# Kernel tuning notes

Hardware: AMD Instinct MI355X
Metric: run time of the kernel (lower is better)

Reference implementation:

```python
import jax, jax.numpy as jnp
from jax import lax

D_MODEL = 1024
BATCH = 8
SEQ = 8192
DEPTH = 1

CTX_LEN = 256
GRID_W = 64
LRU_WIDTH = 512
LRU_HEADS = 8
LRU_HEAD_DIM = LRU_WIDTH // LRU_HEADS
LRU_CONV_W = 4
LRU_CONV_LEFT = 2
LRU_C = 8.0
MLA_HEADS = 8
QK_NOPE_DIM = 64
QK_ROPE_DIM = 32
QK_HEAD_DIM = QK_NOPE_DIM + QK_ROPE_DIM
V_HEAD_DIM = 64
Q_LORA_RANK = 256
KV_LORA_RANK = 128
MLA_WIDTH = MLA_HEADS * V_HEAD_DIM
MLA_SCALE = QK_HEAD_DIM ** -0.5
ROPE_PAIRS_PER_AXIS = QK_ROPE_DIM // 4
ROPE_BASE = 10000.0
Q_BLOCK = 128
MIX_WIDTH = LRU_WIDTH + MLA_WIDTH
OFF_GATE = LRU_WIDTH
OFF_CQ = 2 * LRU_WIDTH
OFF_CKV = OFF_CQ + Q_LORA_RANK
OFF_KR = OFF_CKV + KV_LORA_RANK
IN_PROJ_WIDTH = OFF_KR + QK_ROPE_DIM
D_FF = 2816
FFN_CONV_W = 3
FFN_CONV_LEFT = 1
N_MOD = 6
NORM_EPS = 1e-6


def rms_norm(x, g):
    xf = x.astype(jnp.float32)
    y = xf * lax.rsqrt(jnp.mean(xf * xf, axis=-1, keepdims=True) + NORM_EPS)
    return (y * g.astype(jnp.float32)).astype(x.dtype)


def modulate(h, shift, scale):
    return h * (1 + scale) + shift


def dwconv(x, w, b, left):
    k_width = w.shape[0]
    n = x.shape[1]
    xp = jnp.pad(x, ((0, 0), (left, k_width - 1 - left), (0, 0)))
    out = b
    for k in range(k_width):
        out = out + xp[:, k:k + n] * w[k]
    return out


def axial_rope_tables(n_tokens, dtype):
    rows = n_tokens // GRID_W
    row = jnp.repeat(jnp.arange(rows, dtype=jnp.float32), GRID_W)
    col = jnp.tile(jnp.arange(GRID_W, dtype=jnp.float32), rows)
    inv_freq = ROPE_BASE ** (-jnp.arange(ROPE_PAIRS_PER_AXIS, dtype=jnp.float32) / ROPE_PAIRS_PER_AXIS)
    ang = jnp.concatenate([row[:, None] * inv_freq, col[:, None] * inv_freq], axis=-1)
    return jnp.cos(ang).astype(dtype), jnp.sin(ang).astype(dtype)


def axial_rope(x, cos, sin):
    p = ROPE_PAIRS_PER_AXIS
    xr1, xr2, xc1, xc2 = jnp.split(x, 4, axis=-1)
    cr, cc = cos[..., :p], cos[..., p:]
    sr, sc = sin[..., :p], sin[..., p:]
    return jnp.concatenate([xr1 * cr - xr2 * sr, xr2 * cr + xr1 * sr,
                            xc1 * cc - xc2 * sc, xc2 * cc + xc1 * sc], axis=-1)


def split_in_proj(p):
    return (p[..., :OFF_GATE], p[..., OFF_GATE:OFF_CQ], p[..., OFF_CQ:OFF_CKV],
            p[..., OFF_CKV:OFF_KR], p[..., OFF_KR:IN_PROJ_WIDTH])


def rglru_coeffs(xc, w_a, b_a, w_x, b_x, lam):
    bsz, n, _ = xc.shape
    xh = xc.reshape(bsz, n, LRU_HEADS, LRU_HEAD_DIM)
    r = jax.nn.sigmoid(jnp.einsum('blhi,hij->blhj', xh, w_a).reshape(bsz, n, LRU_WIDTH) + b_a)
    i = jax.nn.sigmoid(jnp.einsum('blhi,hij->blhj', xh, w_x).reshape(bsz, n, LRU_WIDTH) + b_x)
    log_a = -LRU_C * r.astype(jnp.float32) * jax.nn.softplus(-lam.astype(jnp.float32))
    a = jnp.exp(log_a)
    u = jnp.sqrt(-jnp.expm1(2 * log_a)) * (i * xc).astype(jnp.float32)
    return a, u


def linear_scan(a, u, h0, reverse):
    if reverse:
        a, u = jnp.flip(a, 1), jnp.flip(u, 1)
    combine = lambda l, r: (l[0] * r[0], r[0] * l[1] + r[1])
    a_cum, u_cum = lax.associative_scan(combine, (a, u), axis=1)
    h = u_cum if h0 is None else a_cum * h0[:, None, :] + u_cum
    return jnp.flip(h, 1) if reverse else h


def mla_keys_values(ckv, kr, g_kv, w_ukv, cos, sin):
    bsz, n, _ = ckv.shape
    kv = (rms_norm(ckv, g_kv) @ w_ukv).reshape(bsz, n, MLA_HEADS, QK_NOPE_DIM + V_HEAD_DIM)
    k_nope, v = kv[..., :QK_NOPE_DIM], kv[..., QK_NOPE_DIM:]
    if cos is not None:
        kr = axial_rope(kr, cos, sin)
    k_rope = jnp.broadcast_to(kr[:, :, None, :], (bsz, n, MLA_HEADS, QK_ROPE_DIM))
    return jnp.concatenate([k_nope, k_rope], axis=-1), v


def mla_queries(cq, g_q, w_uq, cos, sin):
    bsz, n, _ = cq.shape
    q = (rms_norm(cq, g_q) @ w_uq).reshape(bsz, n, MLA_HEADS, QK_HEAD_DIM)
    q_nope, q_rope = q[..., :QK_NOPE_DIM], q[..., QK_NOPE_DIM:]
    if cos is not None:
        q_rope = axial_rope(q_rope, cos, sin)
    return jnp.concatenate([q_nope, q_rope], axis=-1)


def softmax_attention(q, k, v):
    s = jnp.einsum('bqhd,bkhd->bhqk', q, k).astype(jnp.float32) * MLA_SCALE
    p = jax.nn.softmax(s, axis=-1).astype(v.dtype)
    return jnp.einsum('bhqk,bkhd->bqhd', p, v)


def token_mixers(h_lat, h_ctx, cos, sin, w_in, lru_conv_w, lru_conv_b, lru_w_a, lru_b_a,
                 lru_w_x, lru_b_x, lru_lambda, mla_g_q, mla_w_uq, mla_g_kv, mla_w_ukv, w_out,
                 with_ctx_out):
    bsz, n_lat, _ = h_lat.shape
    n_ctx = h_ctx.shape[1]
    xr_l, gr_l, cq_l, ckv_l, kr_l = split_in_proj(h_lat @ w_in)
    xr_c, gr_c, cq_c, ckv_c, kr_c = split_in_proj(h_ctx @ w_in)

    xcv_l = dwconv(xr_l, lru_conv_w, lru_conv_b, LRU_CONV_LEFT)
    xcv_c = dwconv(xr_c, lru_conv_w, lru_conv_b, LRU_CONV_LEFT)
    lat_states, ctx_states = [], []
    for d, reverse in enumerate((False, True)):
        params_d = (lru_w_a[d], lru_b_a[d], lru_w_x[d], lru_b_x[d], lru_lambda[d])
        a_c, u_c = rglru_coeffs(xcv_c, *params_d)
        h_c = linear_scan(a_c, u_c, None, reverse)
        h0 = h_c[:, 0] if reverse else h_c[:, -1]
        a_l, u_l = rglru_coeffs(xcv_l, *params_d)
        lat_states.append(linear_scan(a_l, u_l, h0, reverse))
        ctx_states.append(h_c)
    y_lru_l = (lat_states[0] + lat_states[1]).astype(h_lat.dtype) * jax.nn.gelu(gr_l)

    k_c, v_c = mla_keys_values(ckv_c, kr_c, mla_g_kv, mla_w_ukv, None, None)
    k_l, v_l = mla_keys_values(ckv_l, kr_l, mla_g_kv, mla_w_ukv, cos, sin)
    q_l = mla_queries(cq_l, mla_g_q, mla_w_uq, cos[:, None], sin[:, None])
    k_all = jnp.concatenate([k_c, k_l], axis=1)
    v_all = jnp.concatenate([v_c, v_l], axis=1)
    n_blocks = n_lat // Q_BLOCK
    q_blocks = q_l.reshape(bsz, n_blocks, Q_BLOCK, MLA_HEADS, QK_HEAD_DIM).swapaxes(0, 1)
    o_blocks = lax.map(lambda qb: softmax_attention(qb, k_all, v_all), q_blocks)
    y_mla_l = o_blocks.swapaxes(0, 1).reshape(bsz, n_lat, MLA_WIDTH)
    y_lat = jnp.concatenate([y_lru_l, y_mla_l], axis=-1) @ w_out
    if not with_ctx_out:
        return y_lat, None

    y_lru_c = (ctx_states[0] + ctx_states[1]).astype(h_ctx.dtype) * jax.nn.gelu(gr_c)
    q_c = mla_queries(cq_c, mla_g_q, mla_w_uq, None, None)
    y_mla_c = softmax_attention(q_c, k_c, v_c).reshape(bsz, n_ctx, MLA_WIDTH)
    y_ctx = jnp.concatenate([y_lru_c, y_mla_c], axis=-1) @ w_out
    return y_lat, y_ctx


def conv_ffn(h, w_up, conv_w, conv_b, w_down):
    up = dwconv(h @ w_up, conv_w, conv_b, FFN_CONV_LEFT)
    u, g = up[..., :D_FF], up[..., D_FF:]
    return (jax.nn.silu(g) * u) @ w_down


def setup_inputs(seed: int = 0) -> dict:
    key = jax.random.key(seed)
    ks = jax.random.split(key, 32)
    L = DEPTH
    f32 = jnp.float32

    def nrm(k, shape, scale):
        return jax.random.normal(k, shape, f32) * scale

    def gain(k, shape):
        return 1.0 + 0.1 * jax.random.normal(k, shape, f32)

    a8 = jax.random.uniform(ks[17], (L, 2, LRU_WIDTH), f32, minval=0.9, maxval=0.999)
    a_base = a8 ** (1.0 / LRU_C)
    lam = jnp.log(a_base) - jnp.log1p(-a_base)
    return {
        "x": nrm(ks[0], (BATCH, SEQ, D_MODEL), 1.0),
        "c": nrm(ks[1], (BATCH, D_MODEL), 1.0),
        "ctx": nrm(ks[2], (BATCH, CTX_LEN, D_MODEL), 1.0),
        "c_ctx": nrm(ks[3], (D_MODEL,), 1.0),
        "w_mod": nrm(ks[4], (L, D_MODEL, N_MOD * D_MODEL), D_MODEL ** -0.5),
        "b_mod": nrm(ks[5], (L, N_MOD * D_MODEL), 0.02),
        "g_pre_mix": gain(ks[6], (L, D_MODEL)),
        "g_post_mix": gain(ks[7], (L, D_MODEL)),
        "g_pre_ffn": gain(ks[8], (L, D_MODEL)),
        "g_post_ffn": gain(ks[9], (L, D_MODEL)),
        "w_in": nrm(ks[10], (L, D_MODEL, IN_PROJ_WIDTH), D_MODEL ** -0.5),
        "lru_conv_w": nrm(ks[11], (L, LRU_CONV_W, LRU_WIDTH), LRU_CONV_W ** -0.5),
        "lru_conv_b": nrm(ks[12], (L, LRU_WIDTH), 0.02),
        "lru_w_a": nrm(ks[13], (L, 2, LRU_HEADS, LRU_HEAD_DIM, LRU_HEAD_DIM), LRU_HEAD_DIM ** -0.5),
        "lru_b_a": nrm(ks[14], (L, 2, LRU_WIDTH), 0.1),
        "lru_w_x": nrm(ks[15], (L, 2, LRU_HEADS, LRU_HEAD_DIM, LRU_HEAD_DIM), LRU_HEAD_DIM ** -0.5),
        "lru_b_x": nrm(ks[16], (L, 2, LRU_WIDTH), 0.1),
        "lru_lambda": lam,
        "mla_g_q": gain(ks[18], (L, Q_LORA_RANK)),
        "mla_w_uq": nrm(ks[19], (L, Q_LORA_RANK, MLA_HEADS * QK_HEAD_DIM), Q_LORA_RANK ** -0.5),
        "mla_g_kv": gain(ks[20], (L, KV_LORA_RANK)),
        "mla_w_ukv": nrm(ks[21], (L, KV_LORA_RANK, MLA_HEADS * (QK_NOPE_DIM + V_HEAD_DIM)), KV_LORA_RANK ** -0.5),
        "w_out": nrm(ks[22], (L, MIX_WIDTH, D_MODEL), MIX_WIDTH ** -0.5),
        "ffn_w_up": nrm(ks[23], (L, D_MODEL, 2 * D_FF), D_MODEL ** -0.5),
        "ffn_conv_w": nrm(ks[24], (L, FFN_CONV_W, 2 * D_FF), FFN_CONV_W ** -0.5),
        "ffn_conv_b": nrm(ks[25], (L, 2 * D_FF), 0.02),
        "ffn_w_down": nrm(ks[26], (L, D_FF, D_MODEL), D_FF ** -0.5),
    }


def reference(x, c, ctx, c_ctx, w_mod, b_mod, g_pre_mix, g_post_mix, g_pre_ffn, g_post_ffn,
              w_in, lru_conv_w, lru_conv_b, lru_w_a, lru_b_a, lru_w_x, lru_b_x, lru_lambda,
              mla_g_q, mla_w_uq, mla_g_kv, mla_w_ukv, w_out, ffn_w_up, ffn_conv_w, ffn_conv_b,
              ffn_w_down):
    n_lat = x.shape[1]
    cos, sin = axial_rope_tables(n_lat, x.dtype)
    xc = ctx
    for l in range(DEPTH):
        last = l == DEPTH - 1
        mod_l = jax.nn.silu(c) @ w_mod[l] + b_mod[l]
        mod_c = jax.nn.silu(c_ctx) @ w_mod[l] + b_mod[l]
        sh1, sc1, gt1, sh2, sc2, gt2 = jnp.split(mod_l[:, None, :], N_MOD, axis=-1)
        csh1, csc1, cgt1, csh2, csc2, cgt2 = jnp.split(mod_c, N_MOD, axis=-1)

        h_l = modulate(rms_norm(x, g_pre_mix[l]), sh1, sc1)
        h_c = modulate(rms_norm(xc, g_pre_mix[l]), csh1, csc1)
        y_l, y_c = token_mixers(h_l, h_c, cos, sin, w_in[l], lru_conv_w[l], lru_conv_b[l],
                                lru_w_a[l], lru_b_a[l], lru_w_x[l], lru_b_x[l], lru_lambda[l],
                                mla_g_q[l], mla_w_uq[l], mla_g_kv[l], mla_w_ukv[l], w_out[l],
                                not last)
        x = x + gt1 * rms_norm(y_l, g_post_mix[l])
        f_l = conv_ffn(modulate(rms_norm(x, g_pre_ffn[l]), sh2, sc2),
                       ffn_w_up[l], ffn_conv_w[l], ffn_conv_b[l], ffn_w_down[l])
        x = x + gt2 * rms_norm(f_l, g_post_ffn[l])

        if not last:
# ... rest of the reference not shown
```

## Files before the change

### kernel.hip

```cpp
#include <hip/hip_runtime.h>
#include <hip/hip_cooperative_groups.h>
#include <cstdio>
#include <cstdint>
namespace cg = cooperative_groups;
#ifndef MK_COOP
#define MK_COOP 1
#endif
namespace pg8 {
#define PG8_LAS __attribute__((address_space(3)))
typedef unsigned short bf16_t;
typedef short bf16x8 __attribute__((ext_vector_type(8)));
typedef float f32x4 __attribute__((ext_vector_type(4)));
typedef unsigned u32x4 __attribute__((ext_vector_type(4)));
constexpr int BM = 256, BK = 64, HALF = 128, HTB = HALF * BK * 2  , STAGE_BYTES = 8 * HTB, NXCD = 8, WGM = 8;

__host__ __device__ __forceinline__ int lds_byte(int r, int c) { const int st = (r >> 4) * 2 + (c >> 5), rr = r & 15, cc = c & 31, ob = rr * 64 + cc * 2; return st * 1024 + (ob ^ (((ob >> 9) & 1) << 5)); }
__host__ __device__ __forceinline__ void stage_rc(int b, int& R, int& C) { const int st = b / 1024, sb = b % 1024, swz = sb ^ (((sb >> 9) & 1) << 5); R = (st >> 1) * 16 + swz / 64; C = (st & 1) * 32 + (swz % 64) / 2; }
__host__ __device__ __forceinline__ int perm32(int rho) { const int n = rho >> 4, i = rho & 15; return 8 * (i >> 2) + 4 * n + (i & 3); }

struct Unit { int pm, pn; };
struct Gemm { const bf16_t* A; const bf16_t* Bt; int M, N, K, lda, ldb; };

struct StaticOrder {
    int nM, nN, nwg, G, c;
// ... 278 lines not shown
}
__device__ __forceinline__ void qpost_phase(const GAS bf16_t* __restrict__ QR, const GAS float* __restrict__ ssq, const GAS float* __restrict__ RT, GAS bf16_t* __restrict__ Q, int gtid, int NT) {
#pragma unroll 4
    for (int task = gtid; task < MLAT * 96; task += NT) {
        const int row = task / 96, c8 = task - row * 96, h = c8 / 12, dc = c8 - h * 12, b = row >> 13, s = row & 8191;
        const float sc = rsqrtf(ssq[row] * (1.f / 256.f) + EPS) * QSCALE;
        const u32x4 mine = *(const GAS u32x4*)(QR + (size_t)row * 768 + 8 * c8);
        float v[8];
#pragma unroll
        for (int j = 0; j < 4; ++j) { v[2 * j] = bflo(mine[j]) * sc; v[2 * j + 1] = bfhi(mine[j]) * sc; }
        if (dc >= 8) { const int fq = dc - 8; const u32x4 oth = *(const GAS u32x4*)(QR + (size_t)row * 768 + 8 * (c8 ^ 1));
            const GAS float* rt = RT + (fq < 2 ? (s >> 6) : (s & 63)) * 16;
#pragma unroll
            for (int j = 0; j < 8; ++j) { const float pt = ((j & 1) ? bfhi(oth[j >> 1]) : bflo(oth[j >> 1])) * sc, cs = rt[2 * j], sn = rt[2 * j + 1];
                v[j] = (fq & 1) ? v[j] * cs + pt * sn : v[j] * cs - pt * sn; } }
        u32x4 w; w.x = pk2(v[0], v[1]); w.y = pk2(v[2], v[3]); w.z = pk2(v[4], v[5]); w.w = pk2(v[6], v[7]);
        *(GAS u32x4*)(Q + ((size_t)((b * 8 + h) * SEQ + s)) * 96 + 8 * dc) = w;
    }
}
__device__ __forceinline__ void kvpost_phase(const GAS bf16_t* __restrict__ KVR, const GAS float* __restrict__ sskv, GAS bf16_t* __restrict__ Kb, GAS bf16_t* __restrict__ Vt, int gtid, int NT) {
#pragma unroll 4
    for (int task = gtid; task < MALL * 64; task += NT) {
        const int row = task >> 6, c = task & 63, h = c >> 3, dd = (c & 7) * 8; const bool lat = row < MLAT;
        const int b = lat ? (row >> 13) : ((row - MLAT) >> 8), pos = lat ? (CTX + (row & 8191)) : ((row - MLAT) & 255);
        const float rs = rsqrtf(sskv[row] * (1.f / 128.f) + EPS);
        const u32x4 mine = *(const GAS u32x4*)(KVR + (size_t)row * 1024 + h * 128 + dd);
        u32x4 w;
#pragma unroll
        for (int j = 0; j < 4; ++j) w[j] = pk2(bflo(mine[j]) * rs, bfhi(mine[j]) * rs);
        *(GAS u32x4*)(Kb + ((size_t)(b * 8 + h) * KVLEN + pos) * 96 + dd) = w;
    }
#pragma unroll 2
    for (int task = gtid; task < (MALL / 8) * 512; task += NT) {
        const int rg = task >> 9, hd = task & 511, h = hd >> 6, d = hd & 63, row0 = rg * 8; const bool lat = row0 < MLAT;
        const int b = lat ? (row0 >> 13) : ((row0 - MLAT) >> 8), pos0 = lat ? (CTX + (row0 & 8191)) : ((row0 - MLAT) & 255);
        float v[8];
#pragma unroll
        for (int i = 0; i < 8; ++i) v[i] = bf2f(KVR[(size_t)(row0 + i) * 1024 + h * 128 + 64 + d]) * rsqrtf(sskv[row0 + i] * (1.f / 128.f) + EPS);
        u32x4 w; w.x = pk2(v[0], v[1]); w.y = pk2(v[2], v[3]); w.z = pk2(v[4], v[5]); w.w = pk2(v[6], v[7]);
        *(GAS u32x4*)(Vt + ((size_t)((b * 8 + h) * 64 + d)) * KVLEN + pos0) = w;
    }
}
__device__ __forceinline__ void krope_phase(const GAS bf16_t* __restrict__ P, GAS bf16_t* __restrict__ Kb, const GAS float* __restrict__ RT, int gtid, int NT) {
#pragma unroll 2
    for (int task = gtid; task < MALL * 4; task += NT) {
        const int row = task >> 2, fq = task & 3; const bool lat = row < MLAT;
        const int b = lat ? (row >> 13) : ((row - MLAT) >> 8), s = row & 8191, pos = lat ? (CTX + s) : ((row - MLAT) & 255);
        const u32x4 mine = *(const GAS u32x4*)(P + (size_t)row * PW + 1408 + 8 * fq), oth = *(const GAS u32x4*)(P + (size_t)row * PW + 1408 + 8 * (fq ^ 1));
        float v[8], pt[8];
#pragma unroll
        for (int j = 0; j < 4; ++j) { v[2 * j] = bflo(mine[j]); v[2 * j + 1] = bfhi(mine[j]); pt[2 * j] = bflo(oth[j]); pt[2 * j + 1] = bfhi(oth[j]); }
        if (lat) { const GAS float* rt = RT + (fq < 2 ? (s >> 6) : (s & 63)) * 16;
#pragma unroll
            for (int j = 0; j < 8; ++j) { const float cs = rt[2 * j], sn = rt[2 * j + 1]; v[j] = (fq & 1) ? v[j] * cs + pt[j] * sn : v[j] * cs - pt[j] * sn; } }
        u32x4 w; w.x = pk2(v[0], v[1]); w.y = pk2(v[2], v[3]); w.z = pk2(v[4], v[5]); w.w = pk2(v[6], v[7]);
#pragma unroll
        for (int h = 0; h < 8; ++h) *(GAS u32x4*)(Kb + ((size_t)(b * 8 + h) * KVLEN + pos) * 96 + 64 + 8 * fq) = w;
    }
}
#define MFMA32(a, b, c) __builtin_amdgcn_mfma_f32_32x32x16_bf16((a), (b), (c), 0, 0, 0)
__device__ __forceinline__ void gates_phase(const GAS float* __restrict__ cw, const GAS float* __restrict__ cb, const GAS float* __restrict__ b_a, const GAS float* __restrict__ b_x, const GAS float* __restrict__ lam, LAS unsigned char* lds, const GAS bf16_t* __restrict__ P, const GAS bf16_t* __restrict__ Wg, GAS unsigned* __restrict__ LU, int wave, int lane) {
    LAS bf16_t* xs = (LAS bf16_t*)(lds + wave * 4608);
    const int r32 = lane & 31, hi = lane >> 5;
    for (int unit = blockIdx.x; unit < (MALL / 256) * 8; unit += gridDim.x) {
        const int pm = unit >> 3, h = unit & 7, m0 = pm * 256 + wave * 32;
        const int s0 = m0 < MLAT ? (m0 & ~8191) : (MLAT + ((m0 - MLAT) & ~255)), slen = m0 < MLAT ? SEQ : CTX;
        {
            const int tok = lane >> 1, m = m0 + tok;
#pragma unroll
            for (int c8 = 0; c8 < 4; ++c8) { const int ch = (lane & 1) * 32 + c8 * 8, gch = h * 64 + ch;
                float acc[8];
                { const f32x4 b0 = *(const GAS f32x4*)(cb + gch), b1 = *(const GAS f32x4*)(cb + gch + 4);
                  acc[0] = b0.x; acc[1] = b0.y; acc[2] = b0.z; acc[3] = b0.w; acc[4] = b1.x; acc[5] = b1.y; acc[6] = b1.z; acc[7] = b1.w; }
#pragma unroll
                for (int k = 0; k < 4; ++k) { const int mm = m + k - 2;
                    if (mm >= s0 && mm < s0 + slen) { const u32x4 xv = *(const GAS u32x4*)(P + (size_t)mm * PW + gch);
                        const f32x4 w0 = *(const GAS f32x4*)(cw + k * 512 + gch), w1 = *(const GAS f32x4*)(cw + k * 512 + gch + 4);
                        acc[0] += w0.x * bflo(xv.x); acc[1] += w0.y * bfhi(xv.x); acc[2] += w0.z * bflo(xv.y); acc[3] += w0.w * bfhi(xv.y);
                        acc[4] += w1.x * bflo(xv.z); acc[5] += w1.y * bfhi(xv.z); acc[6] += w1.z * bflo(xv.w); acc[7] += w1.w * bfhi(xv.w); } }
                u32x4 o; o.x = pk2(acc[0], acc[1]); o.y = pk2(acc[2], acc[3]); o.z = pk2(acc[4], acc[5]); o.w = pk2(acc[6], acc[7]);
                *(LAS u32x4*)(xs + tok * 72 + ch) = o; }
        }
        LDS_WAIT();
        bf16x8 afr[4];
#pragma unroll
        for (int ks = 0; ks < 4; ++ks) afr[ks] = *(const LAS bf16x8*)(xs + r32 * 72 + 16 * ks + 8 * hi);
#pragma unroll
        for (int jh = 0; jh < 2; ++jh) {
            f32x16 acc4[4];
#pragma unroll
            for (int q = 0; q < 4; ++q) {
#pragma unroll
                for (int i = 0; i < 16; ++i) acc4[q][i] = 0.f;
                const GAS bf16_t* wrow = Wg + (size_t)(h * 256 + (2 * q + jh) * 32 + r32) * 64 + 8 * hi;
#pragma unroll
                for (int ks = 0; ks < 4; ++ks) { const bf16x8 bfr = *(const GAS bf16x8*)(wrow + 16 * ks); acc4[q] = MFMA32(afr[ks], bfr, acc4[q]); }
            }
            const int ch = jh * 32 + r32, gch = h * 64 + ch;
            float ba[2], bx[2], sp[2];
#pragma unroll
            for (int d = 0; d < 2; ++d) { ba[d] = b_a[d * 512 + gch]; bx[d] = b_x[d * 512 + gch]; const float nl = -lam[d * 512 + gch];
                sp[d] = 8.f * 1.4426950408889634f * (nl > 20.f ? nl : log1pf(__expf(nl))); }
#pragma unroll
            for (int i = 0; i < 16; ++i) { const int row = crow(i, hi); const float xv = bf2f(xs[row * 72 + ch]);
#pragma unroll
                for (int d = 0; d < 2; ++d) { const float r = sigmoidf_(acc4[2 * d][i] + ba[d]), ig = sigmoidf_(acc4[2 * d + 1][i] + bx[d]);
                    const float la2 = -r * sp[d]; const float uu = __builtin_amdgcn_sqrtf(fmaxf(1.f - __builtin_amdgcn_exp2f(2.f * la2), 0.f)) * (ig * xv);
                    LU[((size_t)(m0 + row) * 2 + d) * 512 + gch] = pk2(la2, uu); } }
        }
        LDS_WAIT();
    }
}
__device__ __forceinline__ void scan_agg(const GAS unsigned* __restrict__ LU, GAS f32x2* __restrict__ AGG, int gw, int NGW, int lane) {
    for (int task = gw; task < NB * 2 * (NCH + 1) * 8; task += NGW) {
        const int cgp = task & 7, c = (task >> 3) % (NCH + 1), d = (task / (8 * (NCH + 1))) & 1, b = task / (16 * (NCH + 1));
        const int ch = cgp * 64 + lane, row0 = c < NCH ? b * SEQ + c * CHL : MLAT + b * CTX;
        float A = 1.f, U = 0.f;
#pragma unroll 16
        for (int t = 0; t < CHL; ++t) { const int tt = d ? CHL - 1 - t : t; const unsigned w = LU[((size_t)(row0 + tt) * 2 + d) * 512 + ch];
            const float av = __builtin_amdgcn_exp2f(bflo(w)); A *= av; U = av * U + bfhi(w); }
        AGG[(size_t)((b * 2 + d) * (NCH + 1) + c) * 512 + ch] = (f32x2){A, U};
    }
}
__device__ __forceinline__ float gelu_tanh(float x) { const float z = 0.7978845608028654f * (x + 0.044715f * x * x * x);
    return x * __builtin_amdgcn_rcpf(1.f + __builtin_amdgcn_exp2f(-2.8853900817779268f * z)); }
__device__ __forceinline__ void scan_final(const GAS unsigned* __restrict__ LU, const GAS f32x2* __restrict__ AGG, const GAS bf16_t* __restrict__ P, GAS bf16_t* __restrict__ A2, int gw, int NGW, int lane) {
    constexpr int BT = 16;
    for (int task = gw; task < NB * NCH * 8; task += NGW) {
        const int cgp = task & 7, c = (task >> 3) & (NCH - 1), b = task / (8 * NCH), ch = cgp * 64 + lane, row0 = b * SEQ + c * CHL;
        const GAS f32x2* ag0 = AGG + (size_t)((b * 2 + 0) * (NCH + 1)) * 512 + ch; const GAS f32x2* ag1 = AGG + (size_t)((b * 2 + 1) * (NCH + 1)) * 512 + ch;
        float hf = ag0[(size_t)NCH * 512].y;
        for (int cc = 0; cc < c; ++cc) { const f32x2 g = ag0[(size_t)cc * 512]; hf = g.x * hf + g.y; }
        float hb = ag1[(size_t)NCH * 512].y;
        for (int cc = NCH - 1; cc > c; --cc) { const f32x2 g = ag1[(size_t)cc * 512]; hb = g.x * hb + g.y; }
#pragma unroll 1
        for (int t0 = 0; t0 < CHL; t0 += BT) { unsigned w[BT];
#pragma unroll
            for (int i = 0; i < BT; ++i) w[i] = LU[((size_t)(row0 + t0 + i) * 2 + 0) * 512 + ch];
#pragma unroll
            for (int i = 0; i < BT; ++i) { hf = __builtin_amdgcn_exp2f(bflo(w[i])) * hf + bfhi(w[i]); A2[(size_t)(row0 + t0 + i) * DM + ch] = (bf16_t)f2bf(hf); } }
#pragma unroll 1
        for (int t0 = CHL - BT; t0 >= 0; t0 -= BT) { unsigned w[BT]; bf16_t f[BT], gr[BT];
#pragma unroll
            for (int i = 0; i < BT; ++i) { w[i] = LU[((size_t)(row0 + t0 + i) * 2 + 1) * 512 + ch]; f[i] = A2[(size_t)(row0 + t0 + i) * DM + ch]; gr[i] = P[(size_t)(row0 + t0 + i) * PW + 512 + ch]; }
#pragma unroll
            for (int i = BT - 1; i >= 0; --i) { hb = __builtin_amdgcn_exp2f(bflo(w[i])) * hb + bfhi(w[i]);
                A2[(size_t)(row0 + t0 + i) * DM + ch] = (bf16_t)f2bf((bf2f(f[i]) + hb) * gelu_tanh(bf2f(gr[i]))); } }
    }
}
constexpr int AT_KROW = 208, AT_VROW = 144;
constexpr float AT_THR = 8.f;
__device__ __forceinline__ unsigned cvtpk(float lo, float hi) { typedef float f2 __attribute__((ext_vector_type(2))); typedef __bf16 b2 __attribute__((ext_vector_type(2))); f2 v = {lo, hi}; b2 r = __builtin_convertvector(v, b2); return __builtin_bit_cast(unsigned, r); }
#define AT_SOFTMAX(P, M, L, O0, O1, PW0, PW1) do { \
        float mx_ = fmaxf(fmaxf(P[0], P[1]), fmaxf(P[2], P[3])); \
        _Pragma("unroll") for (int i_ = 4; i_ < 16; i_ += 4) mx_ = fmaxf(fmaxf(mx_, P[i_]), fmaxf(fmaxf(P[i_ + 1], P[i_ + 2]), P[i_ + 3])); \
        mx_ = fmaxf(mx_, __shfl_xor(mx_, 32)); \
        if (__any(mx_ > M + AT_THR)) { const float mn_ = fmaxf(M, mx_), al_ = __builtin_amdgcn_exp2f(M - mn_); M = mn_; L *= al_; \
            _Pragma("unroll") for (int i_ = 0; i_ < 16; ++i_) { O0[i_] *= al_; O1[i_] *= al_; } } \
        float s_ = 0.f; \
        _Pragma("unroll") for (int i_ = 0; i_ < 16; ++i_) { P[i_] = __builtin_amdgcn_exp2f(P[i_] - M); s_ += P[i_]; } \
        L += s_; \
        _Pragma("unroll") for (int j_ = 0; j_ < 4; ++j_) { PW0[j_] = cvtpk(P[2 * j_], P[2 * j_ + 1]); PW1[j_] = cvtpk(P[8 + 2 * j_], P[9 + 2 * j_]); } } while (0)
__device__ __forceinline__ void glds16(const GAS void* gsrc, unsigned lds_dst) {
    unsigned keep;
    asm volatile("s_mov_b32 %0, m0\n\ts_mov_b32 m0, %2\n\ts_nop 0\n\tglobal_load_lds_dwordx4 %1, off\n\ts_mov_b32 m0, %0" : "=&s"(keep) : "v"(gsrc), "s"(lds_dst) : "memory");
}
constexpr int AT_SLOT = 22 * 1024, AT_VOFF = 13 * 1024, AT_NP = 22;
__device__ __forceinline__ void attn_unit(LAS unsigned char* lds, const GAS bf16_t* __restrict__ Q, const GAS bf16_t* __restrict__ K, const GAS bf16_t* __restrict__ Vt, GAS bf16_t* __restrict__ A2, int b, int h, int qb, int tid, int wave, int lane) {
    const int r32 = lane & 31, hi = lane >> 5, q0 = qb * 512 + wave * 64;
    const GAS bf16_t* Qp = Q + ((size_t)((b * 8 + h) * SEQ + q0 + r32)) * 96 + 8 * hi;
    bf16x8 qa[6], qc[6];
#pragma unroll
    for (int d0 = 0; d0 < 6; ++d0) { qa[d0] = *(const GAS bf16x8*)(Qp + 16 * d0); qc[d0] = *(const GAS bf16x8*)(Qp + 32 * 96 + 16 * d0); }
    const GAS unsigned char* Kg = (const GAS unsigned char*)(K + (size_t)(b * 8 + h) * KVLEN * 96);
    const GAS unsigned char* Vg = (const GAS unsigned char*)(Vt + (size_t)(b * 8 + h) * 64 * KVLEN);
    const unsigned ldsb = (unsigned)(size_t)lds;
    const GAS unsigned char* src[3]; int stride[3]; unsigned dsto[3];
#pragma unroll
    for (int k = 0; k < 3; ++k) { int j = wave + 8 * k; if (j >= AT_NP) j -= 8; const int id = j * 64 + lane;
        if (j < 13) { const int row = id / 13; int col = id - row * 13; if (col == 12) col = 0; src[k] = Kg + row * 192 + col * 16; stride[k] = 12288; }
        else { const int idv = id - 832, d = idv / 9; int c = idv - d * 9; if (c == 8) c = 0; src[k] = Vg + ((size_t)d * KVLEN + c * 8) * 2; stride[k] = 128; }
        dsto[k] = ldsb + j * 1024; }
#define AT_ISSUE(t, slot) do { _Pragma("unroll") for (int k_ = 0; k_ < 3; ++k_) glds16(src[k_] + (size_t)(t) * stride[k_], (unsigned)__builtin_amdgcn_readfirstlane(dsto[k_] + (slot) * AT_SLOT)); } while (0)
    f32x16 oA0, oA1, oB0, oB1;
#pragma unroll
    for (int i = 0; i < 16; ++i) { oA0[i] = 0.f; oA1[i] = 0.f; oB0[i] = 0.f; oB1[i] = 0.f; }
    float mA = -1e30f, mB = -1e30f, lA = 0.f, lB = 0.f;
    constexpr int NT_ = KVLEN / 64;
    AT_ISSUE(0, 0); AT_ISSUE(1, 1);
    int slot = 0, nslot = 2;
#pragma unroll 1
    for (int t = 0; t < NT_; ++t) {
        if (t + 1 < NT_) asm volatile("s_waitcnt vmcnt(3) lgkmcnt(0)\n\ts_barrier" ::: "memory"); else asm volatile("s_waitcnt vmcnt(0) lgkmcnt(0)\n\ts_barrier" ::: "memory");
        if (t + 2 < NT_) AT_ISSUE(t + 2, nslot);
        const LAS unsigned char* sb = lds + slot * AT_SLOT;
#pragma unroll
        for (int hh = 0; hh < 2; ++hh) {
            const LAS unsigned char* kb = sb + (32 * hh + r32) * AT_KROW + hi * 16;
            f32x16 pA, pB;
#pragma unroll
            for (int i = 0; i < 16; ++i) { pA[i] = 0.f; pB[i] = 0.f; }
#pragma unroll
            for (int d0 = 0; d0 < 6; ++d0) { const bf16x8 a0 = *(const LAS bf16x8*)(kb + d0 * 32); pA = MFMA32(a0, qa[d0], pA); pB = MFMA32(a0, qc[d0], pB); }
            u32x4 pwA0, pwA1, pwB0, pwB1;
            AT_SOFTMAX(pA, mA, lA, oA0, oA1, pwA0, pwA1);
            AT_SOFTMAX(pB, mB, lB, oB0, oB1, pwB0, pwB1);
            const LAS unsigned char* vb = sb + AT_VOFF + r32 * AT_VROW + hi * 8 + hh * 64;
#pragma unroll
            for (int ks = 0; ks < 2; ++ks) {
                const s16x4 lo0 = *(const LAS s16x4*)(vb + ks * 32), hi0 = *(const LAS s16x4*)(vb + ks * 32 + 16);
                const s16x4 lo1 = *(const LAS s16x4*)(vb + 32 * AT_VROW + ks * 32), hi1 = *(const LAS s16x4*)(vb + 32 * AT_VROW + ks * 32 + 16);
                const bf16x8 va0 = __builtin_shufflevector(lo0, hi0, 0, 1, 2, 3, 4, 5, 6, 7), va1 = __builtin_shufflevector(lo1, hi1, 0, 1, 2, 3, 4, 5, 6, 7);
                const bf16x8 pa = __builtin_bit_cast(bf16x8, ks ? pwA1 : pwA0), pb = __builtin_bit_cast(bf16x8, ks ? pwB1 : pwB0);
                oA0 = MFMA32(va0, pa, oA0); oA1 = MFMA32(va1, pa, oA1); oB0 = MFMA32(va0, pb, oB0); oB1 = MFMA32(va1, pb, oB1);
            }
        }
        slot = slot == 2 ? 0 : slot + 1; nslot = nslot == 2 ? 0 : nslot + 1;
    }
    asm volatile("s_waitcnt lgkmcnt(0)\n\ts_barrier" ::: "memory");
    {   const float inv = 1.f / (lA + __shfl_xor(lA, 32));
        GAS bf16_t* op = A2 + (size_t)(b * SEQ + q0 + r32) * DM + 512 + h * 64 + 4 * hi;
#pragma unroll
        for (int g = 0; g < 4; ++g) { u32x2 w0, w1; w0.x = pk2(oA0[4 * g] * inv, oA0[4 * g + 1] * inv); w0.y = pk2(oA0[4 * g + 2] * inv, oA0[4 * g + 3] * inv);
            w1.x = pk2(oA1[4 * g] * inv, oA1[4 * g + 1] * inv); w1.y = pk2(oA1[4 * g + 2] * inv, oA1[4 * g + 3] * inv);
            *(GAS u32x2*)(op + 8 * g) = w0; *(GAS u32x2*)(op + 32 + 8 * g) = w1; } }
    {   const float inv = 1.f / (lB + __shfl_xor(lB, 32));
        GAS bf16_t* op = A2 + (size_t)(b * SEQ + q0 + 32 + r32) * DM + 512 + h * 64 + 4 * hi;
#pragma unroll
        for (int g = 0; g < 4; ++g) { u32x2 w0, w1; w0.x = pk2(oB0[4 * g] * inv, oB0[4 * g + 1] * inv); w0.y = pk2(oB0[4 * g + 2] * inv, oB0[4 * g + 3] * inv);
            w1.x = pk2(oB1[4 * g] * inv, oB1[4 * g + 1] * inv); w1.y = pk2(oB1[4 * g + 2] * inv, oB1[4 * g + 3] * inv);
            *(GAS u32x2*)(op + 8 * g) = w0; *(GAS u32x2*)(op + 32 + 8 * g) = w1; } }
#undef AT_ISSUE
}
__device__ __forceinline__ void p7_rows(const GAS float* __restrict__ x, const GAS float* __restrict__ g_post, const GAS float* __restrict__ g_pre, GAS float* __restrict__ out, const GAS float* __restrict__ mod, const GAS bf16_t* __restrict__ Y, GAS bf16_t* __restrict__ H2, int gw, int NGW, int lane) {
    for (int m0 = 2 * gw; m0 < MLAT; m0 += 2 * NGW) {
        const GAS float* md = mod + (m0 >> 13) * NMOD;
        f32x4 y[2][4], xv[2][4]; float ss[2];
#pragma unroll
        for (int r = 0; r < 2; ++r) { ss[r] = 0.f;
#pragma unroll
            for (int j = 0; j < 4; ++j) { const u32x2 w = *(const GAS u32x2*)(Y + (size_t)(m0 + r) * DM + 4 * lane + 256 * j); xv[r][j] = *(const GAS f32x4*)(x + (size_t)(m0 + r) * DM + 4 * lane + 256 * j);
                y[r][j] = (f32x4){bflo(w.x), bfhi(w.x), bflo(w.y), bfhi(w.y)}; ss[r] += y[r][j].x * y[r][j].x + y[r][j].y * y[r][j].y + y[r][j].z * y[r][j].z + y[r][j].w * y[r][j].w; } }
#pragma unroll
        for (int r = 0; r < 2; ++r) { const int m = m0 + r;
            const float rs = rsqrtf(wave_sum(ss[r]) * (1.f / DM) + EPS); float s2 = 0.f;
// ... 55 lines not shown
                o[i] = gv * __builtin_amdgcn_rcpf(1.f + __builtin_amdgcn_exp2f(-1.4426950408889634f * gv)) * uv; }
            u32x4 w; w.x = pk2(o[0], o[1]); w.y = pk2(o[2], o[3]); w.z = pk2(o[4], o[5]); w.w = pk2(o[6], o[7]);
            *(GAS u32x4*)(G + (size_t)(r0 + r) * DFF + j0) = w;
            pu = cu; pg = cg_; cu = nu; cg_ = ng;
        }
    }
}
constexpr int NPH = 17;
__global__ void __launch_bounds__(512, 2) fwd_kernel(Args a) {
    extern __shared__ __attribute__((aligned(16))) unsigned char lds_raw[];
    LAS unsigned char* lds = (LAS unsigned char*)lds_raw;
    const int lo = a.ph_lo, hi_ = a.ph_hi;
#if MK_COOP
    cg::grid_group grid = cg::this_grid();
#endif
    typedef pg8::EpiBf16<0> EpiB;
    constexpr int MH = MLAT / 2;
#ifndef REPMASK
#define REPMASK 0
#endif
    bool repeated = false;
#pragma unroll 1
    for (int ph = lo; ph < hi_; ++ph) {
        int tid = threadIdx.x; asm volatile("" : "+v"(tid));
        int G = gridDim.x, bx = blockIdx.x; asm volatile("" : "+s"(G), "+s"(bx));
        const int lane = tid & 63, wave = __builtin_amdgcn_readfirstlane(tid >> 6);
        const int vcu = (G % 8 == 0) ? (bx % 8) * (G / 8) + bx / 8 : bx;
        const int gw = vcu * 8 + wave, NGW = G * 8, gtid = bx * 512 + tid, NTH = G * 512;
        unsigned char* ws_ = a.ws; asm volatile("" : "+s"(ws_)); GAS unsigned char* ws = (GAS unsigned char*)ws_;
        GAS float* mod = (GAS float*)(ws + WS_MOD); GAS float* ssq = (GAS float*)(ws + WS_SSQ); GAS float* sskv = (GAS float*)(ws + WS_SSKV);
        GAS bf16_t* Win = (GAS bf16_t*)(ws + WS_WIN); GAS bf16_t* Wq = (GAS bf16_t*)(ws + WS_WQ); GAS bf16_t* Wkv = (GAS bf16_t*)(ws + WS_WKV); GAS bf16_t* Wg = (GAS bf16_t*)(ws + WS_WG);
        GAS bf16_t* Wout = (GAS bf16_t*)(ws + WS_WOUT); GAS bf16_t* Wup = (GAS bf16_t*)(ws + WS_WUP); GAS bf16_t* Wdn = (GAS bf16_t*)(ws + WS_WDN);
        GAS f32x2* AGG = (GAS f32x2*)(ws + WS_AGG); GAS float* RT = (GAS float*)(ws + WS_ROPE);
        GAS bf16_t* H = (GAS bf16_t*)(ws + WS_R1); GAS bf16_t* KVR = H; GAS bf16_t* H2 = H; GAS bf16_t* Qb = (GAS bf16_t*)(ws + WS_Q);
        GAS bf16_t* P = (GAS bf16_t*)(ws + WS_R2); GAS bf16_t* Y = P; GAS bf16_t* Fb = P;
        GAS unsigned* LU = (GAS unsigned*)(ws + WS_LU); GAS bf16_t* Kb = (GAS bf16_t*)(ws + WS_K); GAS bf16_t* Vb = (GAS bf16_t*)(ws + WS_V); GAS bf16_t* A2 = (GAS bf16_t*)(ws + WS_A2); GAS bf16_t* QR = A2;
        GAS bf16_t* UP = (GAS bf16_t*)(ws + WS_UP); GAS bf16_t* Gb = (GAS bf16_t*)(ws + WS_G);
        float* outp_ = a.out; asm volatile("" : "+s"(outp_)); GAS float* outp = (GAS float*)outp_;
        pg8::Gemm g{nullptr, nullptr, 0, 0, 0, 0, 0}; GAS bf16_t* O = nullptr; int ldc = 0;
        switch (ph) {
            case 2:  g = pg8::Gemm{(const bf16_t*)(H), (const bf16_t*)(Win), MALL, PW, DM, DM, DM}; O = P; ldc = PW; break;
            case 4:  g = pg8::Gemm{(const bf16_t*)(P + 1024), (const bf16_t*)(Wq), MLAT, 768, 256, PW, 256}; O = QR; ldc = 768; break;
            case 5:  g = pg8::Gemm{(const bf16_t*)(P + 1280), (const bf16_t*)(Wkv), MALL, 1024, 256, PW, 256}; O = KVR; ldc = 1024; break;
            case 8:  g = pg8::Gemm{(const bf16_t*)(A2), (const bf16_t*)(Wout), MLAT, DM, DM, DM, DM}; O = Y; ldc = DM; break;
            case 10: g = pg8::Gemm{(const bf16_t*)(H2), (const bf16_t*)(Wup), MH, 2 * DFF, DM, DM, DM}; O = UP; ldc = 2 * DFF; break;
            case 13: g = pg8::Gemm{(const bf16_t*)(H2 + (size_t)MH * DM), (const bf16_t*)(Wup), MH, 2 * DFF, DM, DM, DM}; O = UP; ldc = 2 * DFF; break;
            case 12: g = pg8::Gemm{(const bf16_t*)(Gb), (const bf16_t*)(Wdn), MH, DM, DFF, DFF, DFF}; O = Fb; ldc = DM; break;
            case 15: g = pg8::Gemm{(const bf16_t*)(Gb), (const bf16_t*)(Wdn), MH, DM, DFF, DFF, DFF}; O = Fb + (size_t)MH * DM; ldc = DM; break;
            default: break;
        }
        if (g.A != nullptr) {
            pg8::StaticOrder S; S.init(g.M, g.N, G, bx); EpiB E{(bf16_t*)O, ldc, nullptr, 0, 0, 1.f};
            pg8::gemm_phase<EpiB, pg8::StaticOrder, true, true>(lds, g, S, E, tid);
        }
#ifndef NGM
#define NGM 0x1ffff
#endif
#define NG(k) ((NGM >> (k)) & 1)
        else if (NG(0) && ph == 0) {
            prep_mat<0>(argp(10), nullptr, Win, 1536, 1024, gtid, NTH); prep_mat<1>(argp(18), argp(19), Wq, 768, 256, gtid, NTH); prep_mat<2>(argp(20), argp(21), Wkv, 1024, 256, gtid, NTH);
            prep_mat<3>(argp(13), argp(15), Wg, 2048, 64, gtid, NTH); prep_mat<4>(argp(22), nullptr, Wout, 1024, 1024, gtid, NTH); prep_mat<5>(argp(23), nullptr, Wup, 5632, 1024, gtid, NTH);
            prep_mat<6>(argp(26), nullptr, Wdn, 1024, 2816, gtid, NTH);
            if (gtid < 1024) { const int pos = gtid >> 3, j = gtid & 7; const float invf[8] = {1.f, 0.31622776601683794f, 0.1f, 0.031622776601683794f, 0.01f, 0.0031622776601683794f, 0.001f, 0.00031622776601683794f};
                const float ang = (float)pos * invf[j]; RT[2 * gtid] = cosf(ang); RT[2 * gtid + 1] = sinf(ang); }
            mod_phase(argp(1), argp(3), argp(4), argp(5), mod, (LAS float*)(lds + wave * 4096), gw, NGW, lane);
        } else if (NG(1) && ph == 1) {
            p1_rows(argp(0), argp(2), argp(6), mod, H, gw, NGW, lane);
        } else if (NG(3) && ph == 3) {
            gates_phase(argp(11), argp(12), argp(14), argp(16), argp(17), lds, P, Wg, LU, wave, lane);
            ss_phase(P, ssq, sskv, gw, NGW, lane);
        } else if (NG(6) && ph == 6) {
            scan_agg(LU, AGG, gw, NGW, lane); krope_phase(P, Kb, RT, gtid, NTH); qpost_phase(QR, ssq, RT, Qb, gtid, NTH); kvpost_phase(KVR, sskv, Kb, Vb, gtid, NTH);
        } else if (NG(7) && ph == 7) {
            scan_final(LU, AGG, P, A2, gw, NGW, lane);
            const int upb = (NB * 8 * 16 + G - 1) / G, u0 = vcu * upb, u1 = min(NB * 8 * 16, u0 + upb);
            __syncthreads();
            for (int unit = u0; unit < u1; ++unit) { const int bh = unit >> 4, qb = unit & 15; attn_unit(lds, Qb, Kb, Vb, A2, bh >> 3, bh & 7, qb, tid, wave, lane); }
        } else if (NG(9) && ph == 9) {
            p7_rows(argp(0), argp(7), argp(8), outp, mod, Y, H2, gw, NGW, lane);
        } else if (NG(11) && (ph == 11 || ph == 14)) {
            convgate_phase(argp(24), argp(25), UP, Gb, ph == 14 ? 1 : 0, gtid, NTH);
        } else if (NG(16) && ph == 16) {
            p11_rows(argp(9), outp, mod, Fb, gw, NGW, lane);
        }
        __syncthreads();
#if MK_COOP
        if (ph + 1 < hi_ && ph != 3 && ph != 4) grid.sync();
#endif
        if (REPMASK) { if (((REPMASK >> ph) & 1) && !repeated) { repeated = true; --ph; } else repeated = false; }
    }
}

extern "C" void kernel_launch(void* const* d_in, const int* in_sizes, int n_in, void* d_out, int out_size, void* d_ws, size_t ws_size, hipStream_t stream) {
    static int grid = 0;
    if (grid == 0) {
        if (n_in != 27 || out_size != MLAT * DM || ws_size < WS_END) { fprintf(stderr, "kernel_launch: unexpected shapes (n_in %d, out %d, ws %zu)\n", n_in, out_size, ws_size); grid = -1; return; }
        int dev = 0, cus = 0, per_cu = 0;
        if (hipGetDevice(&dev) != hipSuccess || hipDeviceGetAttribute(&cus, hipDeviceAttributeMultiprocessorCount, dev) != hipSuccess) { grid = -1; return; }
        if (hipFuncSetAttribute((const void*)fwd_kernel, hipFuncAttributeMaxDynamicSharedMemorySize, LDS_BYTES) != hipSuccess) { fprintf(stderr, "kernel_launch: hipFuncSetAttribute failed\n"); grid = -1; return; }
        if (hipOccupancyMaxActiveBlocksPerMultiprocessor(&per_cu, (const void*)fwd_kernel, 512, LDS_BYTES) != hipSuccess || per_cu < 1) { fprintf(stderr, "kernel_launch: occupancy query says %d\n", per_cu); }
        (void)hipGetLastError();
        grid = cus;
    }
    if (grid < 0) return;
    (void)hipMemsetAsync((char*)d_ws + WS_CTL, 0, CTL_BYTES, stream);
    Args a{};
    for (int i = 0; i < 27; ++i) a.in[i] = (const float*)d_in[i];
    a.out = (float*)d_out; a.ws = (unsigned char*)d_ws;
#if MK_COOP
    a.ph_lo = 0; a.ph_hi = NPH;
// ... 8 lines not shown
```

Measured before the change: 4.858 ms.

## Fuse scan chunk aggregation into gates and Q post-processing into attention

The gates phase now computes per-chunk RG-LRU (A,U) aggregates in registers and LDS while it writes LU, so the separate scan_agg pass in phase 6 is dropped. The Q normalisation, scaling and 2-D rotary step is moved into the attention unit's Q load, which removes the qpost pass and its Q buffer write and re-read. The kvpost V-transpose task order is remapped for better coalescing, and K/V LDS reads are permuted so V fragments load as one 16-byte read. This adds block-wide syncs in the gates loop and more per-unit work in attention. The K-row index permutation must stay consistent with the V layout.

```diff
diff --git a/kernel.hip b/kernel.hip
--- a/kernel.hip
+++ b/kernel.hip
@@ -334,7 +334,7 @@
     }
 #pragma unroll 2
     for (int task = gtid; task < (MALL / 8) * 512; task += NT) {
-        const int rg = task >> 9, hd = task & 511, h = hd >> 6, d = hd & 63, row0 = rg * 8; const bool lat = row0 < MLAT;
+        const int pg = task & 7, dd = (task >> 3) & 7, rest = task >> 6, hd8 = rest & 63, rb = rest >> 6, h = hd8 >> 3, d = (hd8 & 7) * 8 + dd, row0 = rb * 64 + pg * 8; const bool lat = row0 < MLAT;
         const int b = lat ? (row0 >> 13) : ((row0 - MLAT) >> 8), pos0 = lat ? (CTX + (row0 & 8191)) : ((row0 - MLAT) & 255);
         float v[8];
 #pragma unroll
@@ -361,8 +361,9 @@
     }
 }
 #define MFMA32(a, b, c) __builtin_amdgcn_mfma_f32_32x32x16_bf16((a), (b), (c), 0, 0, 0)
-__device__ __forceinline__ void gates_phase(const GAS float* __restrict__ cw, const GAS float* __restrict__ cb, const GAS float* __restrict__ b_a, const GAS float* __restrict__ b_x, const GAS float* __restrict__ lam, LAS unsigned char* lds, const GAS bf16_t* __restrict__ P, const GAS bf16_t* __restrict__ Wg, GAS unsigned* __restrict__ LU, int wave, int lane) {
+__device__ __forceinline__ void gates_phase(const GAS float* __restrict__ cw, const GAS float* __restrict__ cb, const GAS float* __restrict__ b_a, const GAS float* __restrict__ b_x, const GAS float* __restrict__ lam, LAS unsigned char* lds, const GAS bf16_t* __restrict__ P, const GAS bf16_t* __restrict__ Wg, GAS unsigned* __restrict__ LU, GAS f32x2* __restrict__ AGG, int tid, int wave, int lane) {
     LAS bf16_t* xs = (LAS bf16_t*)(lds + wave * 4608);
+    LAS f32x2* wagg = (LAS f32x2*)(lds + 8 * 4608);
     const int r32 = lane & 31, hi = lane >> 5;
     for (int unit = blockIdx.x; unit < (MALL / 256) * 8; unit += gridDim.x) {
         const int pm = unit >> 3, h = unit & 7, m0 = pm * 256 + wave * 32;
@@ -403,14 +404,41 @@
 #pragma unroll
             for (int d = 0; d < 2; ++d) { ba[d] = b_a[d * 512 + gch]; bx[d] = b_x[d * 512 + gch]; const float nl = -lam[d * 512 + gch];
                 sp[d] = 8.f * 1.4426950408889634f * (nl > 20.f ? nl : log1pf(__expf(nl))); }
+            unsigned wv[16][2];
 #pragma unroll
             for (int i = 0; i < 16; ++i) { const int row = crow(i, hi); const float xv = bf2f(xs[row * 72 + ch]);
 #pragma unroll
                 for (int d = 0; d < 2; ++d) { const float r = sigmoidf_(acc4[2 * d][i] + ba[d]), ig = sigmoidf_(acc4[2 * d + 1][i] + bx[d]);
                     const float la2 = -r * sp[d]; const float uu = __builtin_amdgcn_sqrtf(fmaxf(1.f - __builtin_amdgcn_exp2f(2.f * la2), 0.f)) * (ig * xv);
-                    LU[((size_t)(m0 + row) * 2 + d) * 512 + gch] = pk2(la2, uu); } }
+                    wv[i][d] = pk2(la2, uu);
+                    LU[((size_t)(m0 + row) * 2 + d) * 512 + gch] = wv[i][d]; } }
+#pragma unroll
+            for (int d = 0; d < 2; ++d) {
+                float Ar[4], Ur[4];
+#pragma unroll
+                for (int g = 0; g < 4; ++g) { float A = 1.f, U = 0.f;
+#pragma unroll
+                    for (int jj = 0; jj < 4; ++jj) { const int j = d ? 3 - jj : jj; const unsigned w = wv[4 * g + j][d]; const float av = __builtin_amdgcn_exp2f(bflo(w)); A *= av; U = av * U + bfhi(w); }
+                    Ar[g] = A; Ur[g] = U; }
+                float A = 1.f, U = 0.f;
+#pragma unroll
+                for (int gg = 0; gg < 4; ++gg) { const int g = d ? 3 - gg : gg;
+                    const float Ao = __shfl_xor(Ar[g], 32), Uo = __shfl_xor(Ur[g], 32);
+                    if (d == 0) { U = Ar[g] * U + Ur[g]; A *= Ar[g]; U = Ao * U + Uo; A *= Ao; }
+                    else        { U = Ao * U + Uo; A *= Ao; U = Ar[g] * U + Ur[g]; A *= Ar[g]; } }
+                if (hi == 0) wagg[(wave * 2 + d) * 64 + ch] = (f32x2){A, U};
+            }
         }
         LDS_WAIT();
+        __syncthreads();
+        if (tid < 128) {
+            const int d = tid >> 6, ch = tid & 63; float A = 1.f, U = 0.f;
+#pragma unroll
+            for (int ww = 0; ww < 8; ++ww) { const int w = d ? 7 - ww : ww; const f32x2 g = wagg[(w * 2 + d) * 64 + ch]; U = g.x * U + g.y; A *= g.x; }
+            const int b = pm < MLAT / 256 ? (pm >> 5) : (pm - MLAT / 256), c = pm < MLAT / 256 ? (pm & 31) : NCH;
+            AGG[(size_t)((b * 2 + d) * (NCH + 1) + c) * 512 + h * 64 + ch] = (f32x2){A, U};
+        }
+        __syncthreads();
     }
 }
 __device__ __forceinline__ void scan_agg(const GAS unsigned* __restrict__ LU, GAS f32x2* __restrict__ AGG, int gw, int NGW, int lane) {
@@ -468,12 +496,27 @@
     asm volatile("s_mov_b32 %0, m0\n\ts_mov_b32 m0, %2\n\ts_nop 0\n\tglobal_load_lds_dwordx4 %1, off\n\ts_mov_b32 m0, %0" : "=&s"(keep) : "v"(gsrc), "s"(lds_dst) : "memory");
 }
 constexpr int AT_SLOT = 22 * 1024, AT_VOFF = 13 * 1024, AT_NP = 22;
-__device__ __forceinline__ void attn_unit(LAS unsigned char* lds, const GAS bf16_t* __restrict__ Q, const GAS bf16_t* __restrict__ K, const GAS bf16_t* __restrict__ Vt, GAS bf16_t* __restrict__ A2, int b, int h, int qb, int tid, int wave, int lane) {
-    const int r32 = lane & 31, hi = lane >> 5, q0 = qb * 512 + wave * 64;
-    const GAS bf16_t* Qp = Q + ((size_t)((b * 8 + h) * SEQ + q0 + r32)) * 96 + 8 * hi;
+__device__ __forceinline__ void attn_unit(LAS unsigned char* lds, const GAS bf16_t* __restrict__ QR, const GAS float* __restrict__ ssq, const GAS float* __restrict__ RT, const GAS bf16_t* __restrict__ K, const GAS bf16_t* __restrict__ Vt, GAS bf16_t* __restrict__ A2, int b, int h, int qb, int tid, int wave, int lane) {
+    const int r32 = lane & 31, hi = lane >> 5, q0 = qb * 512 + wave * 64, r32s = (r32 & ~12) | ((r32 & 4) << 1) | ((r32 & 8) >> 1);
     bf16x8 qa[6], qc[6];
 #pragma unroll
-    for (int d0 = 0; d0 < 6; ++d0) { qa[d0] = *(const GAS bf16x8*)(Qp + 16 * d0); qc[d0] = *(const GAS bf16x8*)(Qp + 32 * 96 + 16 * d0); }
+    for (int sub = 0; sub < 2; ++sub) {
+        const int s = q0 + 32 * sub + r32, row = b * SEQ + s;
+        const GAS bf16_t* Qp = QR + (size_t)row * 768 + h * 96 + 8 * hi;
+        const float sc = rsqrtf(ssq[row] * (1.f / 256.f) + EPS) * QSCALE;
+#pragma unroll
+        for (int d0 = 0; d0 < 6; ++d0) {
+            const u32x4 raw = *(const GAS u32x4*)(Qp + 16 * d0);
+            float v[8];
+#pragma unroll
+            for (int j = 0; j < 4; ++j) { v[2 * j] = bflo(raw[j]) * sc; v[2 * j + 1] = bfhi(raw[j]) * sc; }
+            if (d0 >= 4) { const GAS float* rt = RT + (d0 == 4 ? (s >> 6) : (s & 63)) * 16;
+#pragma unroll
+                for (int j = 0; j < 8; ++j) { const float pt = __shfl_xor(v[j], 32), cs = rt[2 * j], sn = rt[2 * j + 1]; v[j] = hi ? v[j] * cs + pt * sn : v[j] * cs - pt * sn; } }
+            u32x4 w; w.x = pk2(v[0], v[1]); w.y = pk2(v[2], v[3]); w.z = pk2(v[4], v[5]); w.w = pk2(v[6], v[7]);
+            if (sub == 0) qa[d0] = __builtin_bit_cast(bf16x8, w); else qc[d0] = __builtin_bit_cast(bf16x8, w);
+        }
+    }
     const GAS unsigned char* Kg = (const GAS unsigned char*)(K + (size_t)(b * 8 + h) * KVLEN * 96);
     const GAS unsigned char* Vg = (const GAS unsigned char*)(Vt + (size_t)(b * 8 + h) * 64 * KVLEN);
     const unsigned ldsb = (unsigned)(size_t)lds;
@@ -498,7 +541,7 @@
         const LAS unsigned char* sb = lds + slot * AT_SLOT;
 #pragma unroll
         for (int hh = 0; hh < 2; ++hh) {
-            const LAS unsigned char* kb = sb + (32 * hh + r32) * AT_KROW + hi * 16;
+            const LAS unsigned char* kb = sb + (32 * hh + r32s) * AT_KROW + hi * 16;
             f32x16 pA, pB;
 #pragma unroll
             for (int i = 0; i < 16; ++i) { pA[i] = 0.f; pB[i] = 0.f; }
@@ -507,12 +550,10 @@
             u32x4 pwA0, pwA1, pwB0, pwB1;
             AT_SOFTMAX(pA, mA, lA, oA0, oA1, pwA0, pwA1);
             AT_SOFTMAX(pB, mB, lB, oB0, oB1, pwB0, pwB1);
-            const LAS unsigned char* vb = sb + AT_VOFF + r32 * AT_VROW + hi * 8 + hh * 64;
+            const LAS unsigned char* vb = sb + AT_VOFF + r32 * AT_VROW + hi * 16 + hh * 64;
 #pragma unroll
             for (int ks = 0; ks < 2; ++ks) {
-                const s16x4 lo0 = *(const LAS s16x4*)(vb + ks * 32), hi0 = *(const LAS s16x4*)(vb + ks * 32 + 16);
-                const s16x4 lo1 = *(const LAS s16x4*)(vb + 32 * AT_VROW + ks * 32), hi1 = *(const LAS s16x4*)(vb + 32 * AT_VROW + ks * 32 + 16);
-                const bf16x8 va0 = __builtin_shufflevector(lo0, hi0, 0, 1, 2, 3, 4, 5, 6, 7), va1 = __builtin_shufflevector(lo1, hi1, 0, 1, 2, 3, 4, 5, 6, 7);
+                const bf16x8 va0 = *(const LAS bf16x8*)(vb + ks * 32), va1 = *(const LAS bf16x8*)(vb + 32 * AT_VROW + ks * 32);
                 const bf16x8 pa = __builtin_bit_cast(bf16x8, ks ? pwA1 : pwA0), pb = __builtin_bit_cast(bf16x8, ks ? pwB1 : pwB0);
                 oA0 = MFMA32(va0, pa, oA0); oA1 = MFMA32(va1, pa, oA1); oB0 = MFMA32(va0, pb, oB0); oB1 = MFMA32(va1, pb, oB1);
             }
@@ -634,9 +675,9 @@
         GAS bf16_t* Win = (GAS bf16_t*)(ws + WS_WIN); GAS bf16_t* Wq = (GAS bf16_t*)(ws + WS_WQ); GAS bf16_t* Wkv = (GAS bf16_t*)(ws + WS_WKV); GAS bf16_t* Wg = (GAS bf16_t*)(ws + WS_WG);
         GAS bf16_t* Wout = (GAS bf16_t*)(ws + WS_WOUT); GAS bf16_t* Wup = (GAS bf16_t*)(ws + WS_WUP); GAS bf16_t* Wdn = (GAS bf16_t*)(ws + WS_WDN);
         GAS f32x2* AGG = (GAS f32x2*)(ws + WS_AGG); GAS float* RT = (GAS float*)(ws + WS_ROPE);
-        GAS bf16_t* H = (GAS bf16_t*)(ws + WS_R1); GAS bf16_t* KVR = H; GAS bf16_t* H2 = H; GAS bf16_t* Qb = (GAS bf16_t*)(ws + WS_Q);
+        GAS bf16_t* H = (GAS bf16_t*)(ws + WS_R1); GAS bf16_t* KVR = H; GAS bf16_t* H2 = H; GAS bf16_t* QR = (GAS bf16_t*)(ws + WS_Q);
         GAS bf16_t* P = (GAS bf16_t*)(ws + WS_R2); GAS bf16_t* Y = P; GAS bf16_t* Fb = P;
-        GAS unsigned* LU = (GAS unsigned*)(ws + WS_LU); GAS bf16_t* Kb = (GAS bf16_t*)(ws + WS_K); GAS bf16_t* Vb = (GAS bf16_t*)(ws + WS_V); GAS bf16_t* A2 = (GAS bf16_t*)(ws + WS_A2); GAS bf16_t* QR = A2;
+        GAS unsigned* LU = (GAS unsigned*)(ws + WS_LU); GAS bf16_t* Kb = (GAS bf16_t*)(ws + WS_K); GAS bf16_t* Vb = (GAS bf16_t*)(ws + WS_V); GAS bf16_t* A2 = (GAS bf16_t*)(ws + WS_A2);
         GAS bf16_t* UP = (GAS bf16_t*)(ws + WS_UP); GAS bf16_t* Gb = (GAS bf16_t*)(ws + WS_G);
         float* outp_ = a.out; asm volatile("" : "+s"(outp_)); GAS float* outp = (GAS float*)outp_;
         pg8::Gemm g{nullptr, nullptr, 0, 0, 0, 0, 0}; GAS bf16_t* O = nullptr; int ldc = 0;
@@ -669,15 +710,24 @@
         } else if (NG(1) && ph == 1) {
             p1_rows(argp(0), argp(2), argp(6), mod, H, gw, NGW, lane);
         } else if (NG(3) && ph == 3) {
-            gates_phase(argp(11), argp(12), argp(14), argp(16), argp(17), lds, P, Wg, LU, wave, lane);
+            gates_phase(argp(11), argp(12), argp(14), argp(16), argp(17), lds, P, Wg, LU, AGG, tid, wave, lane);
             ss_phase(P, ssq, sskv, gw, NGW, lane);
         } else if (NG(6) && ph == 6) {
-            scan_agg(LU, AGG, gw, NGW, lane); krope_phase(P, Kb, RT, gtid, NTH); qpost_phase(QR, ssq, RT, Qb, gtid, NTH); kvpost_phase(KVR, sskv, Kb, Vb, gtid, NTH);
+            krope_phase(P, Kb, RT, gtid, NTH); kvpost_phase(KVR, sskv, Kb, Vb, gtid, NTH);
+#ifdef REP6
+            if (REP6 & 1) { __syncthreads(); scan_agg(LU, AGG, gw, NGW, lane); }
+            if (REP6 & 2) { __syncthreads(); krope_phase(P, Kb, RT, gtid, NTH); }
+            if (REP6 & 4) { __syncthreads(); }
+            if (REP6 & 8) { __syncthreads(); kvpost_phase(KVR, sskv, Kb, Vb, gtid, NTH); }
+#endif
         } else if (NG(7) && ph == 7) {
             scan_final(LU, AGG, P, A2, gw, NGW, lane);
+#ifdef REP7
+            __syncthreads(); scan_final(LU, AGG, P, A2, gw, NGW, lane);
+#endif
             const int upb = (NB * 8 * 16 + G - 1) / G, u0 = vcu * upb, u1 = min(NB * 8 * 16, u0 + upb);
             __syncthreads();
-            for (int unit = u0; unit < u1; ++unit) { const int bh = unit >> 4, qb = unit & 15; attn_unit(lds, Qb, Kb, Vb, A2, bh >> 3, bh & 7, qb, tid, wave, lane); }
+            for (int unit = u0; unit < u1; ++unit) { const int bh = unit >> 4, qb = unit & 15; attn_unit(lds, QR, ssq, RT, Kb, Vb, A2, bh >> 3, bh & 7, qb, tid, wave, lane); }
         } else if (NG(9) && ph == 9) {
             p7_rows(argp(0), argp(7), argp(8), outp, mod, Y, H2, gw, NGW, lane);
         } else if (NG(11) && (ph == 11 || ph == 14)) {
```

After: 4.470 ms. 8.0% less time.
